# Performance work log

Measured on AMD Instinct MI355X. Metric: run time of the kernel, lower is better.

## Reference

```python
import jax, jax.numpy as jnp
from jax import lax
import numpy as np

D_MODEL = 1024
BATCH = 16
SEQ = 256
DEPTH = 4
DEC_BATCH = 2
DEC_SEQ = 1024
PAST_LEN = 512

GRID_W = 64
HEAD_DIM = 64
H_RWKV = 4
H_NA = 4
H_GQA = 8
H_GQA_KV = 2
GQA_GROUP = H_GQA // H_GQA_KV
W_RWKV = H_RWKV * HEAD_DIM
W_NA = H_NA * HEAD_DIM
W_GQA = H_GQA * HEAD_DIM
W_GQA_KV = H_GQA_KV * HEAD_DIM
LORA_W = 64
LORA_A = 64
LORA_G = 128
SHORT_CONV = 3
RWKV_IN = 3 * W_RWKV + 2 * LORA_W + 2 * LORA_A + LORA_G
NA_IN = 3 * W_NA
GQA_IN = W_GQA + 2 * W_GQA_KV
D_IN = RWKV_IN + NA_IN + GQA_IN
NA_ROWS = 8
NA_COLS = 16
Q_BLOCK = 128
ROPE_BASE = 10000.0
ROPE_FREQ = HEAD_DIM // 4
D_FF = ((8 * D_MODEL + 3 * 256 - 1) // (3 * 256)) * 256
DEEPNORM_ALPHA = (2 * DEPTH) ** 0.25
DEEPNORM_BETA = (8 * DEPTH) ** -0.25
LN_EPS = 1e-5
RMS_EPS = 1e-6
GN_EPS = 64e-5
NEG_INF = -1e30


def _layer_norm(x, w, b):
    xf = x.astype(jnp.float32)
    mu = jnp.mean(xf, -1, keepdims=True)
    var = jnp.mean(jnp.square(xf - mu), -1, keepdims=True)
    return ((xf - mu) * lax.rsqrt(var + LN_EPS) * w + b).astype(x.dtype)


def _rms_norm(x, w):
    xf = x.astype(jnp.float32)
    return (xf * lax.rsqrt(jnp.mean(xf * xf, -1, keepdims=True) + RMS_EPS) * w).astype(x.dtype)


def _axial_rope(x):
    t = jnp.arange(x.shape[1])
    inv = ROPE_BASE ** (-jnp.arange(ROPE_FREQ, dtype=jnp.float32) / ROPE_FREQ)

    def rotate(xa, pos):
        ang = pos.astype(jnp.float32)[:, None] * inv
        cos, sin = jnp.cos(ang)[None, :, None, :], jnp.sin(ang)[None, :, None, :]
        x1 = xa[..., :ROPE_FREQ].astype(jnp.float32)
        x2 = xa[..., ROPE_FREQ:].astype(jnp.float32)
        return jnp.concatenate([x1 * cos - x2 * sin, x2 * cos + x1 * sin], -1)

    half = HEAD_DIM // 2
    out = jnp.concatenate([rotate(x[..., :half], t // GRID_W), rotate(x[..., half:], t % GRID_W)], -1)
    return out.astype(x.dtype)


def _blocked_attention(q, k, v):
    b, lq, hk, g, d = q.shape
    qb = jnp.moveaxis(q.reshape(b, lq // Q_BLOCK, Q_BLOCK, hk, g, d), 1, 0)

    def block(qi):
        s = jnp.einsum('bqhgd,bkhd->bhgqk', qi, k).astype(jnp.float32) * d ** -0.5
        p = jax.nn.softmax(s, axis=-1).astype(v.dtype)
        return jnp.einsum('bhgqk,bkhd->bqhgd', p, v)

    o = lax.map(block, qb)
    return jnp.moveaxis(o, 0, 1).reshape(b, lq, hk * g * d)


def _neighbourhood_attention(q, k, v, k_ctx, v_ctx, rpb):
    b, s, h, d = q.shape
    rows = s // GRID_W
    kh = min(NA_ROWS, rows)
    qg = q.reshape(b, rows, GRID_W, h, d)
    kg = k.reshape(b, rows, GRID_W, h, d)
    vg = v.reshape(b, rows, GRID_W, h, d)
    r = jnp.arange(rows)
    row_idx = jnp.clip(r - kh // 2, 0, rows - kh)[:, None] + jnp.arange(kh)[None, :]
    kb = jnp.take(kg, row_idx, axis=1)
    vb = jnp.take(vg, row_idx, axis=1)
    col = jnp.arange(GRID_W)
    c0 = jnp.clip(col - NA_COLS // 2, 0, GRID_W - NA_COLS)
    in_win = (col[None, :] >= c0[:, None]) & (col[None, :] < c0[:, None] + NA_COLS)
    dr = row_idx - r[:, None] + NA_ROWS - 1
    dc = jnp.clip(col[None, :] - col[:, None], 1 - NA_COLS, NA_COLS - 1) + NA_COLS - 1
    bias = rpb[:, dr[:, None, :, None], dc[None, :, None, :]].astype(jnp.float32)
    scale = d ** -0.5
    s_nb = jnp.einsum('brqhd,brjchd->bhrqjc', qg, kb).astype(jnp.float32) * scale + bias
    s_nb = jnp.where(in_win[:, None, :], s_nb, NEG_INF)
    s_ctx = jnp.einsum('brqhd,bkhd->bhrqk', qg, k_ctx).astype(jnp.float32) * scale
    n_nb = kh * GRID_W
    p = jax.nn.softmax(jnp.concatenate([s_nb.reshape(b, h, rows, GRID_W, n_nb), s_ctx], -1), axis=-1)
    p = p.astype(v.dtype)
    o = (jnp.einsum('bhrqjc,brjchd->brqhd', p[..., :n_nb].reshape(b, h, rows, GRID_W, kh, GRID_W), vb)
         + jnp.einsum('bhrqk,bkhd->brqhd', p[..., n_nb:], v_ctx))
    return o.reshape(b, s, h * d)


def _short_conv(x, w):
    n = x.shape[1]
    xp = jnp.pad(x, ((0, 0), (SHORT_CONV // 2, SHORT_CONV // 2), (0, 0)))
    return sum(xp[:, j:j + n] * w[j] for j in range(SHORT_CONV))


def _wkv_scan(s0, r, w, kk, a, k, v, reverse):
    def step(s, inp):
        r_t, w_t, kk_t, a_t, k_t, v_t = inp
        sk = jnp.einsum('bhvk,bhk->bhv', s, kk_t)
        s = (s * w_t[:, :, None, :] - sk[..., None] * (a_t * kk_t)[:, :, None, :]
             + v_t[..., None] * k_t[:, :, None, :])
        return s, jnp.einsum('bhvk,bhk->bhv', s, r_t)

    xs = tuple(jnp.moveaxis(t, 1, 0) for t in (r, w, kk, a, k, v))
    s_fin, o = lax.scan(step, s0, xs, reverse=reverse)
    return s_fin, jnp.moveaxis(o, 0, 1)


def _rwkv_mix(feat, s0_f, s0_b, p):
    conv, w0, w2, a0, a2, g2, k_k, k_a, r_k, lnx_w, lnx_b = p
    b, n, _ = feat.shape
    f = _short_conv(feat, conv).astype(jnp.float32)
    o1, o2, o3 = W_RWKV, 2 * W_RWKV, 3 * W_RWKV
    o4 = o3 + 2 * LORA_W
    o5 = o4 + 2 * LORA_A
    r, k, v = f[..., :o1], f[..., o1:o2], f[..., o2:o3]
    wd = f[..., o3:o4].reshape(b, n, 2, LORA_W)
    ad = f[..., o4:o5].reshape(b, n, 2, LORA_A)
    gd = f[..., o5:]
    log_w = -jax.nn.softplus(-(w0 + jnp.einsum('bndr,drc->bndc', jnp.tanh(wd), w2))) - 0.5
    decay = jnp.exp(-jnp.exp(log_w))
    a = jax.nn.sigmoid(a0 + jnp.einsum('bndr,drc->bndc', ad, a2))
    g = jax.nn.sigmoid(gd) @ g2
    heads = lambda t: t.reshape(t.shape[:-1] + (H_RWKV, HEAD_DIM))
    kk = heads(k * k_k)
    kk = kk / jnp.maximum(jnp.sqrt(jnp.sum(kk * kk, -1, keepdims=True)), 1e-12)
    k_dir = heads(k[:, :, None, :] * (1 + (a - 1) * k_a))
    decay, a = heads(decay), heads(a)
    r_h, v_h = heads(r), heads(v)
    s_f, o_f = _wkv_scan(s0_f.astype(jnp.float32), r_h, decay[:, :, 0], kk, a[:, :, 0], k_dir[:, :, 0], v_h, False)
    s_b, o_b = _wkv_scan(s0_b.astype(jnp.float32), r_h, decay[:, :, 1], kk, a[:, :, 1], k_dir[:, :, 1], v_h, True)
    o = o_f + o_b
    mu = jnp.mean(o, -1, keepdims=True)
    var = jnp.mean(jnp.square(o - mu), -1, keepdims=True)
    o = ((o - mu) * lax.rsqrt(var + GN_EPS)).reshape(b, n, W_RWKV) * lnx_w + lnx_b
    bonus = jnp.sum(r_h * (k_dir[:, :, 0] + k_dir[:, :, 1]) * r_k, -1, keepdims=True) * v_h
    y = (o + bonus.reshape(b, n, W_RWKV)) * g
    return y.astype(feat.dtype), s_f, s_b


def _layer(x, mod, shared, cached):
    (w_in, rwkv_p, rpb, q_norm, k_norm, w_out, ln1_w, ln1_b, w_ffn_in, w_ffn_out, ln2_w, ln2_b) = shared
    shift1, scale1, gate1, shift2, scale2, gate2 = jnp.split(mod, 6, axis=-1)
    b, n = x.shape[:2]
    proj = (x * (1 + scale1) + shift1) @ w_in
    f_rwkv = proj[..., :RWKV_IN]
    f_na = proj[..., RWKV_IN:RWKV_IN + NA_IN].reshape(b, n, 3, H_NA, HEAD_DIM)
    na_q, na_k, na_v = f_na[:, :, 0], f_na[:, :, 1], f_na[:, :, 2]
    f_g = proj[..., RWKV_IN + NA_IN:]
    g_q = _rms_norm(f_g[..., :W_GQA].reshape(b, n, H_GQA, HEAD_DIM), q_norm)
    g_k = _rms_norm(f_g[..., W_GQA:W_GQA + W_GQA_KV].reshape(b, n, H_GQA_KV, HEAD_DIM), k_norm)
    g_v = f_g[..., W_GQA + W_GQA_KV:].reshape(b, n, H_GQA_KV, HEAD_DIM)
    if cached is None:
        s0 = jnp.zeros((b, H_RWKV, HEAD_DIM, HEAD_DIM), jnp.float32)
        o_rwkv, s_f, s_b = _rwkv_mix(f_rwkv, s0, s0, rwkv_p)
        o_na = _blocked_attention(na_q[:, :, :, None], na_k, na_v)
        o_g = _blocked_attention(g_q.reshape(b, n, H_GQA_KV, GQA_GROUP, HEAD_DIM), g_k, g_v)
        ctx_tensors = (jnp.stack([s_f, s_b], 1).astype(x.dtype), na_k, na_v, g_k, g_v)
    else:
        s0_f, s0_b, na_k_ctx, na_v_ctx, g_k_ctx, g_v_ctx = cached
        o_rwkv, _, _ = _rwkv_mix(f_rwkv, s0_f, s0_b, rwkv_p)
        o_na = _neighbourhood_attention(na_q, na_k, na_v, na_k_ctx, na_v_ctx, rpb)
        g_q = _axial_rope(g_q)
        g_k = _axial_rope(g_k)
        keys = jnp.concatenate([g_k_ctx.astype(g_k.dtype), g_k], 1)
        vals = jnp.concatenate([g_v_ctx.astype(g_v.dtype), g_v], 1)
        o_g = _blocked_attention(g_q.reshape(b, n, H_GQA_KV, GQA_GROUP, HEAD_DIM), keys, vals)
        ctx_tensors = None
    mix = jnp.concatenate([o_rwkv, o_na, o_g], -1) @ w_out
    x = _layer_norm(DEEPNORM_ALPHA * x + gate1 * mix, ln1_w, ln1_b)
    gate, up = jnp.split((x * (1 + scale2) + shift2) @ w_ffn_in, 2, axis=-1)
    x = _layer_norm(DEEPNORM_ALPHA * x + gate2 * ((jax.nn.silu(gate) * up) @ w_ffn_out), ln2_w, ln2_b)
    return x, ctx_tensors


def setup_inputs(seed: int = 0) -> dict:
    key = jax.random.key(seed)
    ks = iter(jax.random.split(key, 40))
    nrm = lambda shape, s=1.0: s * jax.random.normal(next(ks), shape, jnp.float32)
    D = D_MODEL
    conv_base = jnp.asarray(np.array([0.25, 0.5, 0.25], np.float32))[None, :, None]
    return {
        'x_prompt': nrm((BATCH, SEQ, D)),
        'x_sample': nrm((DEC_BATCH, DEC_SEQ, D)),
        'state_rwkv': nrm((DEC_BATCH, DEPTH, 2, H_RWKV, HEAD_DIM, HEAD_DIM), 0.5),
        'cache_na_k': nrm((DEC_BATCH, DEPTH, PAST_LEN, H_NA, HEAD_DIM)),
        'cache_na_v': nrm((DEC_BATCH, DEPTH, PAST_LEN, H_NA, HEAD_DIM)),
        'cache_gqa_k': nrm((DEC_BATCH, DEPTH, PAST_LEN, H_GQA_KV, HEAD_DIM)),
        'cache_gqa_v': nrm((DEC_BATCH, DEPTH, PAST_LEN, H_GQA_KV, HEAD_DIM)),
        'c': nrm((DEC_BATCH, D)),
        'c_ctx': nrm((D,)),
        'w_mod': nrm((DEPTH, D, 6 * D), 0.5 * D ** -0.5),
        'b_mod': nrm((DEPTH, 6 * D), 0.02),
        'w_in': nrm((DEPTH, D, D_IN), D ** -0.5),
        'rwkv_conv': conv_base + nrm((DEPTH, SHORT_CONV, RWKV_IN), 0.1),
        'rwkv_w0': nrm((DEPTH, 2, W_RWKV), 0.5),
        'rwkv_w2': nrm((DEPTH, 2, LORA_W, W_RWKV), 0.5 * LORA_W ** -0.5),
        'rwkv_a0': nrm((DEPTH, 2, W_RWKV), 0.5),
        'rwkv_a2': nrm((DEPTH, 2, LORA_A, W_RWKV), 0.5 * LORA_A ** -0.5),
        'rwkv_g2': nrm((DEPTH, LORA_G, W_RWKV), LORA_G ** -0.5),
# ... rest of the reference not shown
```

## Files before the change

### kernel.hip

```cpp
#include <hip/hip_runtime.h>
#include <hip/hip_cooperative_groups.h>
#include <cstdio>
#include <cstdint>
#include <cstring>
namespace cg = cooperative_groups;

#ifndef REPMASK
#define REPMASK 0
#endif
#ifndef SCANVAR
#define SCANVAR 0
#endif
#ifndef REPVAR
#define REPVAR 0
#endif
#ifndef MEGA
#define MEGA 1
#endif

typedef unsigned short u16;
using bf16x8 = __attribute__((ext_vector_type(8))) short;
using f32x4 = __attribute__((ext_vector_type(4))) float;
using v2f = __attribute__((ext_vector_type(2))) float;

#define NTOK 6144
#define NCTX 4096
#define DM 1024
#define DIN 2688
#define DFF 2816
#define NPH 39
#define ALPHA 1.681792830507429f
#define LOG2E 1.4426950408889634f
#define QSCALE (0.125f * LOG2E)

struct Params {
  const float* in[33];
  float *out_yp, *out_ys, *out_st, *out_nak, *out_nav, *out_gk, *out_gv;
  unsigned *bar, *wq;
  float *modp, *mod;
  u16 *winT, *woutT, *wfiT, *wfoT;
  float *X, *X1, *Y, *PROJ, *SC, *G, *BV, *OF, *OB;
  u16 *A, *MIX, *ACT;
  u16 *QNc, *KNc, *VNtc, *QGc, *KGc, *VGtc;
  u16 *QNl, *KNl, *VNtl, *QGl, *KGl, *VGtl;
  u16* loraT; float* rope;
  int never; int pad;
};

__device__ __forceinline__ u16 f2bf(float f) {
  unsigned u = __float_as_uint(f);
  u += 0x7FFFu + ((u >> 16) & 1u);
  return (u16)(u >> 16);
}
__device__ __forceinline__ unsigned pack2(float a, float b) { return (unsigned)f2bf(a) | ((unsigned)f2bf(b) << 16); }
template <int CTRL> __device__ __forceinline__ float dpp_mov(float v) {
  return __int_as_float(__builtin_amdgcn_update_dpp(0, __float_as_int(v), CTRL, 0xF, 0xF, false));
}
__device__ __forceinline__ float reduce16(float v) {
  v += dpp_mov<0xB1>(v);
  v += dpp_mov<0x4E>(v);
  v += dpp_mov<0x141>(v);
// ... 370 lines not shown
    if (it + nblk < NTOK / 4) {
      const float4* s4 = reinterpret_cast<const float4*>(LN_SRC((it + nblk) * 4 + wid));
      nv0 = s4[lane]; nv1 = s4[lane + 64]; nv2 = s4[lane + 128]; nv3 = s4[lane + 192];
    }
    float4 w4[4], b4[4], s4v[4], c4v[4];
    const float* sh = p.mod + ((size_t)(ml * 3 + modrow_of(row)) * 6 + which) * 1024;
    const float* sc = sh + 1024;
#pragma unroll
    for (int i = 0; i < 4; ++i) {
      if (MODE != 0) { w4[i] = reinterpret_cast<const float4*>(lw)[lane + 64 * i]; b4[i] = reinterpret_cast<const float4*>(lb)[lane + 64 * i]; }
      if (!fin) { s4v[i] = reinterpret_cast<const float4*>(sh)[lane + 64 * i]; c4v[i] = reinterpret_cast<const float4*>(sc)[lane + 64 * i]; }
    }
    if (MODE != 0) {
      float s = 0.f;
#pragma unroll
      for (int i = 0; i < 4; ++i) s += v[i].x + v[i].y + v[i].z + v[i].w;
      const float mu = wave_sum(s) * (1.f / 1024.f);
      float q = 0.f;
#pragma unroll
      for (int i = 0; i < 4; ++i) {
        v[i].x -= mu; v[i].y -= mu; v[i].z -= mu; v[i].w -= mu;
        q += v[i].x * v[i].x + v[i].y * v[i].y + v[i].z * v[i].z + v[i].w * v[i].w;
      }
      const float rstd = rsqrtf(wave_sum(q) * (1.f / 1024.f) + 1e-5f);
#pragma unroll
      for (int i = 0; i < 4; ++i) {
        v[i].x = v[i].x * rstd * w4[i].x + b4[i].x; v[i].y = v[i].y * rstd * w4[i].y + b4[i].y;
        v[i].z = v[i].z * rstd * w4[i].z + b4[i].z; v[i].w = v[i].w * rstd * w4[i].w + b4[i].w;
      }
    }
    float* xdst = (MODE == 1 ? p.X1 : p.X) + (size_t)row * DM;
#pragma unroll
    for (int i = 0; i < 4; ++i) reinterpret_cast<float4*>(xdst)[lane + 64 * i] = v[i];
    if (fin) {
      float* o = row < NCTX ? p.out_yp + (size_t)row * DM : p.out_ys + (size_t)(row - NCTX) * DM;
#pragma unroll
      for (int i = 0; i < 4; ++i) reinterpret_cast<float4*>(o)[lane + 64 * i] = v[i];
    } else {
      u16* adst = p.A + (size_t)row * DM;
#pragma unroll
      for (int i = 0; i < 4; ++i) {
        uint2 pk;
        pk.x = pack2(v[i].x * (1.f + c4v[i].x) + s4v[i].x, v[i].y * (1.f + c4v[i].y) + s4v[i].y);
        pk.y = pack2(v[i].z * (1.f + c4v[i].z) + s4v[i].z, v[i].w * (1.f + c4v[i].w) + s4v[i].w);
        reinterpret_cast<uint2*>(adst)[lane + 64 * i] = pk;
      }
    }
  }
#undef LN_SRC
}

#define FLD 772
#define LLD 392
__device__ void prep_phase(const Params& p, int layer, char* smem, int bid, int nblk, int tidx) {
  float* F = reinterpret_cast<float*>(smem);
  u16* LIb = reinterpret_cast<u16*>(smem + 16 * FLD * 4);
  const float* cw = p.in[12] + (size_t)layer * 3 * 1152;
  const u16* LW = p.loraT + (size_t)layer * 98304;
  for (int it = bid; it < NTOK / 16; it += nblk) {
    int tid = tidx;
    asm volatile("" : "+v"(tid));
    const int lane = tid & 63, wid = tid >> 6, fr = lane & 15, fq = lane >> 4;
    const int tok0 = it * 16;
    int b, tpos0, L;
    const bool isctx = tok0 < NCTX;
    if (isctx) { b = tok0 >> 8; tpos0 = tok0 & 255; L = 256; }
    else { const int tl = tok0 - NCTX; b = tl >> 10; tpos0 = tl & 1023; L = 1024; }
#pragma unroll 1
    for (int cg = tid; cg < 288; cg += 256) {
      const int c = cg * 4;
      const float4 w0 = *reinterpret_cast<const float4*>(cw + c);
      const float4 w1 = *reinterpret_cast<const float4*>(cw + 1152 + c);
      const float4 w2 = *reinterpret_cast<const float4*>(cw + 2304 + c);
      const float* pr = p.PROJ + (size_t)tok0 * DIN + c;
      float4 x[18];
#pragma unroll
      for (int i = 0; i < 18; ++i) {
        const int tpos = tpos0 + i - 1;
        x[i] = (tpos >= 0 && tpos < L) ? *reinterpret_cast<const float4*>(pr + (ptrdiff_t)(i - 1) * DIN) : make_float4(0.f, 0.f, 0.f, 0.f);
      }
#pragma unroll
      for (int tt = 0; tt < 16; ++tt) {
        float4 f;
        f.x = w0.x * x[tt].x + w1.x * x[tt + 1].x + w2.x * x[tt + 2].x;
        f.y = w0.y * x[tt].y + w1.y * x[tt + 1].y + w2.y * x[tt + 2].y;
        f.z = w0.z * x[tt].z + w1.z * x[tt + 1].z + w2.z * x[tt + 2].z;
        f.w = w0.w * x[tt].w + w1.w * x[tt + 1].w + w2.w * x[tt + 2].w;
        if (c < 768) { *reinterpret_cast<float4*>(F + tt * FLD + c) = f; }
        else {
          const int cc = c - 768;
          if (cc < 128) { f.x = tanhf(f.x); f.y = tanhf(f.y); f.z = tanhf(f.z); f.w = tanhf(f.w); }
          else if (cc >= 256) { f.x = sigmoidf_(f.x); f.y = sigmoidf_(f.y); f.z = sigmoidf_(f.z); f.w = sigmoidf_(f.w); }
          uint2 pk; pk.x = pack2(f.x, f.y); pk.y = pack2(f.z, f.w);
          *reinterpret_cast<uint2*>(LIb + tt * LLD + cc) = pk;
        }
      }
    }
    __syncthreads();
    f32x4 acc[5][4];
#pragma unroll
    for (int g = 0; g < 5; ++g)
#pragma unroll
      for (int nf = 0; nf < 4; ++nf) acc[g][nf] = (f32x4){0.f, 0.f, 0.f, 0.f};
#pragma unroll
    for (int g = 0; g < 4; ++g) {
      const u16* wt = LW + (size_t)g * 16384;
#pragma unroll
      for (int ks = 0; ks < 2; ++ks) {
        const bf16x8 xb = *reinterpret_cast<const bf16x8*>(LIb + fr * LLD + g * 64 + ks * 32 + fq * 8);
#pragma unroll
        for (int nf = 0; nf < 4; ++nf) {
          const bf16x8 wa = *reinterpret_cast<const bf16x8*>(wt + (size_t)(64 * wid + 16 * nf + fr) * 64 + ks * 32 + fq * 8);
          acc[g][nf] = __builtin_amdgcn_mfma_f32_16x16x32_bf16(wa, xb, acc[g][nf], 0, 0, 0);
        }
      }
      __builtin_amdgcn_sched_barrier(0);
    }
    {
      const u16* wt = LW + 65536;
#pragma unroll
      for (int ks = 0; ks < 4; ++ks) {
        const bf16x8 xb = *reinterpret_cast<const bf16x8*>(LIb + fr * LLD + 256 + ks * 32 + fq * 8);
#pragma unroll
        for (int nf = 0; nf < 4; ++nf) {
          const bf16x8 wa = *reinterpret_cast<const bf16x8*>(wt + (size_t)(64 * wid + 16 * nf + fr) * 128 + ks * 32 + fq * 8);
          acc[4][nf] = __builtin_amdgcn_mfma_f32_16x16x32_bf16(wa, xb, acc[4][nf], 0, 0, 0);
        }
        if (ks == 1) __builtin_amdgcn_sched_barrier(0);
      }
      __builtin_amdgcn_sched_barrier(0);
    }
#ifndef NO_C
    {
      const int tok = tok0 + fr;
      float ss = 0.f, bs = 0.f;
#pragma unroll
      for (int nf = 0; nf < 4; ++nf) {
        const int c0 = 64 * wid + 16 * nf + 4 * fq;
        const float4 r4 = *reinterpret_cast<const float4*>(F + fr * FLD + c0);
        const float4 k4 = *reinterpret_cast<const float4*>(F + fr * FLD + 256 + c0);
        const float4 w00 = *reinterpret_cast<const float4*>(p.in[13] + (size_t)layer * 512 + c0);
        const float4 w01 = *reinterpret_cast<const float4*>(p.in[13] + (size_t)layer * 512 + 256 + c0);
        const float4 a00 = *reinterpret_cast<const float4*>(p.in[15] + (size_t)layer * 512 + c0);
        const float4 a01 = *reinterpret_cast<const float4*>(p.in[15] + (size_t)layer * 512 + 256 + c0);
        const float4 kkw = *reinterpret_cast<const float4*>(p.in[18] + (size_t)layer * 256 + c0);
        const float4 kaw = *reinterpret_cast<const float4*>(p.in[19] + (size_t)layer * 256 + c0);
        const float4 rkw = *reinterpret_cast<const float4*>(p.in[20] + (size_t)layer * 256 + c0);
        const float rr[4] = {r4.x, r4.y, r4.z, r4.w}, kk_[4] = {k4.x, k4.y, k4.z, k4.w};
        const float w0a[4] = {w00.x, w00.y, w00.z, w00.w}, w0b[4] = {w01.x, w01.y, w01.z, w01.w};
        const float a0a[4] = {a00.x, a00.y, a00.z, a00.w}, a0b[4] = {a01.x, a01.y, a01.z, a01.w};
        const float kkw_[4] = {kkw.x, kkw.y, kkw.z, kkw.w}, kaw_[4] = {kaw.x, kaw.y, kaw.z, kaw.w}, rkw_[4] = {rkw.x, rkw.y, rkw.z, rkw.w};
#pragma unroll
        for (int r = 0; r < 4; ++r) {
          {
            const float z = -(w0a[r] + acc[0][nf][r]);
            const float sp = fmaxf(z, 0.f) + log1pf(__expf(-fabsf(z)));
            acc[0][nf][r] = __expf(-__expf(-sp - 0.5f));
          }
          {
            const float z = -(w0b[r] + acc[1][nf][r]);
            const float sp = fmaxf(z, 0.f) + log1pf(__expf(-fabsf(z)));
            acc[1][nf][r] = __expf(-__expf(-sp - 0.5f));
          }
          const float av0 = sigmoidf_(a0a[r] + acc[2][nf][r]);
          const float av1 = sigmoidf_(a0b[r] + acc[3][nf][r]);
          acc[2][nf][r] = av0; acc[3][nf][r] = av1;
          const float k = kk_[r];
          const float kq = k * kkw_[r];
          ss += kq * kq;
          const float kd0 = k * (1.f + (av0 - 1.f) * kaw_[r]);
          const float kd1 = k * (1.f + (av1 - 1.f) * kaw_[r]);
          bs += rr[r] * (kd0 + kd1) * rkw_[r];
        }
        __builtin_amdgcn_sched_barrier(0);
      }
      ss += __shfl_xor(ss, 16); ss += __shfl_xor(ss, 32);
      bs += __shfl_xor(bs, 16); bs += __shfl_xor(bs, 32);
      const float inrm = 1.f / fmaxf(sqrtf(ss), 1e-12f);
#pragma unroll
      for (int nf = 0; nf < 4; ++nf) {
        const int c0 = 64 * wid + 16 * nf + 4 * fq, n0 = 16 * nf + 4 * fq;
        const float4 r4 = *reinterpret_cast<const float4*>(F + fr * FLD + c0);
        const float4 k4 = *reinterpret_cast<const float4*>(F + fr * FLD + 256 + c0);
        const float4 v4 = *reinterpret_cast<const float4*>(F + fr * FLD + 512 + c0);
        const float4 kkw = *reinterpret_cast<const float4*>(p.in[18] + (size_t)layer * 256 + c0);
        const float4 kaw = *reinterpret_cast<const float4*>(p.in[19] + (size_t)layer * 256 + c0);
        const float kk_[4] = {k4.x, k4.y, k4.z, k4.w}, kkw_[4] = {kkw.x, kkw.y, kkw.z, kkw.w}, kaw_[4] = {kaw.x, kaw.y, kaw.z, kaw.w};
        float* sc = p.SC + ((size_t)(tok * 4 + wid) * 9) * 64 + n0;
        float kn[4], kd0[4], kd1[4];
#pragma unroll
        for (int r = 0; r < 4; ++r) {
          kn[r] = kk_[r] * kkw_[r] * inrm;
          kd0[r] = kk_[r] * (1.f + (acc[2][nf][r] - 1.f) * kaw_[r]);
          kd1[r] = kk_[r] * (1.f + (acc[3][nf][r] - 1.f) * kaw_[r]);
        }
        *reinterpret_cast<float4*>(sc) = r4;
        *reinterpret_cast<float4*>(sc + 64) = make_float4(kn[0], kn[1], kn[2], kn[3]);
        *reinterpret_cast<float4*>(sc + 128) = v4;
        *reinterpret_cast<float4*>(sc + 192) = make_float4(acc[0][nf][0], acc[0][nf][1], acc[0][nf][2], acc[0][nf][3]);
        *reinterpret_cast<float4*>(sc + 256) = make_float4(acc[2][nf][0] * kn[0], acc[2][nf][1] * kn[1], acc[2][nf][2] * kn[2], acc[2][nf][3] * kn[3]);
        *reinterpret_cast<float4*>(sc + 320) = make_float4(kd0[0], kd0[1], kd0[2], kd0[3]);
        *reinterpret_cast<float4*>(sc + 384) = make_float4(acc[1][nf][0], acc[1][nf][1], acc[1][nf][2], acc[1][nf][3]);
        *reinterpret_cast<float4*>(sc + 448) = make_float4(acc[3][nf][0] * kn[0], acc[3][nf][1] * kn[1], acc[3][nf][2] * kn[2], acc[3][nf][3] * kn[3]);
        *reinterpret_cast<float4*>(sc + 512) = make_float4(kd1[0], kd1[1], kd1[2], kd1[3]);
        *reinterpret_cast<float4*>(p.G + (size_t)tok * 256 + c0) = make_float4(acc[4][nf][0], acc[4][nf][1], acc[4][nf][2], acc[4][nf][3]);
        *reinterpret_cast<float4*>(p.BV + (size_t)tok * 256 + c0) = make_float4(bs * v4.x, bs * v4.y, bs * v4.z, bs * v4.w);
        __builtin_amdgcn_sched_barrier(0);
      }
    }
#endif
#ifndef NO_D
    const int c = tid;
#pragma unroll
    for (int half = 0; half < 2; ++half) {
      float vv[8];
#pragma unroll
      for (int t8 = 0; t8 < 8; ++t8) {
        const int tt = half * 8 + t8, tok = tok0 + tt;
        const float* pr = p.PROJ + (size_t)tok * DIN + 1152 + c;
        const float q = pr[0], k = pr[256], v = pr[512];
        vv[t8] = v;
        if (isctx) {
          const size_t oi = ((size_t)(b * 4 + layer) * 256 + tpos0 + tt) * 256 + c;
          p.out_nak[oi] = k; p.out_nav[oi] = v;
          p.QNc[(size_t)tok * 256 + c] = f2bf(q * QSCALE);
          p.KNc[(size_t)(b * 4 + (c >> 6)) * 16384 + kf_off(tpos0 + tt, c & 63)] = f2bf(k);
        } else {
          p.QNl[(size_t)(tok - NCTX) * 256 + c] = f2bf(q * QSCALE);
          p.KNl[((size_t)((layer * 2 + b) * 4 + (c >> 6))) * 98304 + kf_off(512 + tpos0 + tt, c & 63)] = f2bf(k);
        }
      }
      if (isctx) pack44_store(p.VNtc + (size_t)(b * 4 + (c >> 6)) * 16384, tpos0 + half * 8, c & 63, vv);
      else pack44_store(p.VNtl + ((size_t)((layer * 2 + b) * 4 + (c >> 6))) * 98304, 512 + tpos0 + half * 8, c & 63, vv);
    }
    {
      const float qn = p.in[24][(size_t)layer * 64 + lane], kn = p.in[25][(size_t)layer * 64 + lane];
      const int fi = lane & 15;
#pragma unroll
      for (int half = 0; half < 2; ++half) {
        float vv[8];
#pragma unroll
        for (int t8 = 0; t8 < 8; ++t8) {
          const int tt = half * 8 + t8, tok = tok0 + tt, tpos = tpos0 + tt;
          const float* pr = p.PROJ + (size_t)tok * DIN + 1920;
          float cs = 1.f, sn = 0.f;
          if (!isctx) {
            const int pos = (lane < 32) ? (tpos >> 6) : (tpos & 63);
            const float2 t2 = *reinterpret_cast<const float2*>(p.rope + (size_t)(pos * 16 + fi) * 2);
            cs = t2.x; sn = t2.y;
            if ((lane & 16) == 0) sn = -sn;
          }
#pragma unroll
          for (int hh = 0; hh < 2; ++hh) {
            float q = pr[hh * 256 + c];
            const float ms = wave_sum(q * q) * (1.f / 64.f);
            q = q * rsqrtf(ms + 1e-6f) * qn;
            if (!isctx) { const float qp = __shfl_xor(q, 16); q = q * cs + qp * sn; }
            if (isctx) p.QGc[(size_t)tok * 512 + hh * 256 + c] = f2bf(q * QSCALE);
            else p.QGl[(size_t)(tok - NCTX) * 512 + hh * 256 + c] = f2bf(q * QSCALE);
          }
          if (wid < 2) {
            float k = pr[512 + c];
            const float ms = wave_sum(k * k) * (1.f / 64.f);
            k = k * rsqrtf(ms + 1e-6f) * kn;
            if (isctx) {
              p.out_gk[((size_t)(b * 4 + layer) * 256 + tpos) * 128 + c] = k;
              p.KGc[(size_t)(b * 2 + (c >> 6)) * 16384 + kf_off(tpos, c & 63)] = f2bf(k);
            } else {
              const float kp = __shfl_xor(k, 16); k = k * cs + kp * sn;
              p.KGl[((size_t)((layer * 2 + b) * 2 + (c >> 6))) * 98304 + kf_off(512 + tpos, c & 63)] = f2bf(k);
            }
          } else {
            const int cv = c - 128;
            const float v = pr[640 + cv];
            vv[t8] = v;
            if (isctx) p.out_gv[((size_t)(b * 4 + layer) * 256 + tpos) * 128 + cv] = v;
          }
        }
        if (wid >= 2) {
          const int cv = c - 128;
          if (isctx) pack44_store(p.VGtc + (size_t)(b * 2 + (cv >> 6)) * 16384, tpos0 + half * 8, cv & 63, vv);
          else pack44_store(p.VGtl + ((size_t)((layer * 2 + b) * 2 + (cv >> 6))) * 98304, 512 + tpos0 + half * 8, cv & 63, vv);
        }
      }
    }
#endif
    __syncthreads();
  }
}

#define ATT_LOAD(KF, VF, CI) { \
    const int ci_ = min((CI), nt - 1); \
    int kb_; \
    if (ci_ < nd) kb_ = ci_ * 32; \
    else { const int e_ = ci_ - nd; const int j_ = (ncc == 2) ? (e_ >> 1) : e_; const int cc_ = cc0 + ((ncc == 2) ? (e_ & 1) : 0); kb_ = 512 + (rb + j_) * 64 + cc_ * 32; } \
    const u16* kp_ = Kb + (size_t)(kb_ >> 4) * 1024 + lane * 8; \
    KF##00 = *reinterpret_cast<const bf16x8*>(kp_); \
    KF##01 = *reinterpret_cast<const bf16x8*>(kp_ + 512); \
    KF##10 = *reinterpret_cast<const bf16x8*>(kp_ + 1024); \
    KF##11 = *reinterpret_cast<const bf16x8*>(kp_ + 1536); \
    const u16* vp_ = Vt + (size_t)(kb_ >> 5) * 2048 + lane * 8; \
    VF##0 = *reinterpret_cast<const bf16x8*>(vp_); \
    VF##1 = *reinterpret_cast<const bf16x8*>(vp_ + 512); \
    VF##2 = *reinterpret_cast<const bf16x8*>(vp_ + 1024); \
    VF##3 = *reinterpret_cast<const bf16x8*>(vp_ + 1536); }

#define ATT_PV(DT, VV) { \
    o[DT][0] *= alpha; o[DT][1] *= alpha; o[DT][2] *= alpha; o[DT][3] *= alpha; \
    o[DT] = __builtin_amdgcn_mfma_f32_16x16x32_bf16(VV, pf.v, o[DT], 0, 0, 0); }

#define ATT_COMPUTE(KF, VF, CI) { \
    const int ci_ = (CI); \
    f32x4 s0 = (f32x4){0.f, 0.f, 0.f, 0.f}, s1 = (f32x4){0.f, 0.f, 0.f, 0.f}; \
    s0 = __builtin_amdgcn_mfma_f32_16x16x32_bf16(KF##00, qf0, s0, 0, 0, 0); \
    s0 = __builtin_amdgcn_mfma_f32_16x16x32_bf16(KF##01, qf1, s0, 0, 0, 0); \
    s1 = __builtin_amdgcn_mfma_f32_16x16x32_bf16(KF##10, qf0, s1, 0, 0, 0); \
    s1 = __builtin_amdgcn_mfma_f32_16x16x32_bf16(KF##11, qf1, s1, 0, 0, 0); \
    float sv[8] = {s0[0], s0[1], s0[2], s0[3], s1[0], s1[1], s1[2], s1[3]}; \
    bool ok[8]; \
    _Pragma("unroll") for (int e = 0; e < 8; ++e) ok[e] = true; \
    if (ci_ >= nd) { \
      const int e_ = ci_ - nd; const int j_ = (ncc == 2) ? (e_ >> 1) : e_; const int cc_ = cc0 + ((ncc == 2) ? (e_ & 1) : 0); \
      const int dr_ = rb + j_ - grow + 7; \
      const int cq = cq0 + fr, c0 = min(max(cq - 8, 0), 48); \
      _Pragma("unroll") for (int e = 0; e < 8; ++e) { \
        const int ck = cc_ * 32 + 16 * (e >> 2) + 4 * fq + (e & 3); \
        ok[e] = (ck >= c0) && (ck < c0 + 16); \
        const int dc = min(max(ck - cq, -15), 15) + 15; \
        const float bias = rpb[dr_ * 31 + dc] * LOG2E; \
        sv[e] = ok[e] ? sv[e] + bias : -1e30f; \
      } \
    } \
    float mx = fmaxf(fmaxf(fmaxf(sv[0], sv[1]), fmaxf(sv[2], sv[3])), fmaxf(fmaxf(sv[4], sv[5]), fmaxf(sv[6], sv[7]))); \
    mx = fmaxf(mx, __shfl_xor(mx, 16)); \
    mx = fmaxf(mx, __shfl_xor(mx, 32)); \
    const float mn = fmaxf(m, mx); \
    const float alpha = exp2f(m - mn); \
    m = mn; \
    float ps = 0.f; \
// ... 69 lines not shown
  for (int pass_ = 0; pass_ < (lat ? 2 : 1); ++pass_) {
  int var_ = pass_ ? SCANVAR : 0;
  asm volatile("" : "+v"(var_)); var_ = __builtin_amdgcn_readfirstlane(var_);
#else
  const int var_ = 0;
#endif
  for (int ch = 0; ch < nch; ++ch) {
    if (ch + 1 < nch && var_ != 3) gload(ch + 1);
    const float* cb = cbuf + (ch & 1) * 6144;
    float osel = 0.f;
    float4 r4, kk4, w4, ak4, kd4; float vv;
    SC_LD(r4, kk4, vv, w4, ak4, kd4, 0)
    float ovp = 0.f;
    if (var_ != 2)
#pragma unroll 8
    for (int tt = 0; tt < 16; ++tt) {
      float4 r4n, kk4n, w4n, ak4n, kd4n; float vvn;
      SC_LD(r4n, kk4n, vvn, w4n, ak4n, kd4n, tt + 1)
      v2f p = S01 * (v2f){kk4.x, kk4.y};
      p = S23 * (v2f){kk4.z, kk4.w} + p;
      float sk = p.x + p.y;
      sk += dpp_mov<0xB1>(sk);  ovp += dpp_mov<0xB1>(ovp);
      sk += dpp_mov<0x4E>(sk);  ovp += dpp_mov<0x4E>(ovp);
      sk += dpp_mov<0x141>(sk); ovp += dpp_mov<0x141>(ovp);
      sk += dpp_mov<0x140>(sk); ovp += dpp_mov<0x140>(ovp);
      osel = (j == tt - 1) ? ovp : osel;
      const v2f vv2 = (v2f){vv, vv}, sk2 = (v2f){sk, sk};
      v2f t01 = (v2f){kd4.x, kd4.y} * vv2; t01 = t01 - (v2f){ak4.x, ak4.y} * sk2;
      v2f t23 = (v2f){kd4.z, kd4.w} * vv2; t23 = t23 - (v2f){ak4.z, ak4.w} * sk2;
      S01 = S01 * (v2f){w4.x, w4.y} + t01;
      S23 = S23 * (v2f){w4.z, w4.w} + t23;
      v2f q = S01 * (v2f){r4.x, r4.y};
      q = S23 * (v2f){r4.z, r4.w} + q;
      ovp = q.x + q.y;
      r4 = r4n; kk4 = kk4n; w4 = w4n; ak4 = ak4n; kd4 = kd4n; vv = vvn;
    }
    ovp = reduce16(ovp);
    osel = (j == 15) ? ovp : osel;
    if (var_ == 0) {
      const int st = ch * 16 + j, t = dir == 0 ? st : L - 1 - st;
      odst[(size_t)(seqbase + t) * 256 + h * 64 + row] = osel;
    } else asm volatile("" :: "v"(osel), "v"(S01), "v"(S23));
    if (ch + 1 < nch && var_ != 3) lstore((ch + 1) & 1);
    asm volatile("s_waitcnt lgkmcnt(0)" ::: "memory");
    __builtin_amdgcn_s_barrier();
  }
#if SCANVAR
  }
#endif
  if (!lat) *reinterpret_cast<float4*>(p.out_st + ((((size_t)(b * 4 + layer) * 2 + dir) * 4 + h) * 64 + row) * 64 + 4 * j) = make_float4(S01.x, S01.y, S23.x, S23.y);
  __syncthreads();
}

__device__ void mixer_phase(const Params& p, int layer, char* smem, int tidx0) {
  int* slot = reinterpret_cast<int*>(smem + 60 * 1024);
  bool first = true;
  for (;;) {
    int tidx = tidx0;
    asm volatile("" : "+v"(tidx));
    const int tid = tidx, wid = tid >> 6;
    __syncthreads();
    if (tid == 0) *slot = first ? (int)blockIdx.x : (int)(gridDim.x + atomicAdd(&p.wq[layer], 1u));
    first = false;
    __syncthreads();
    int it = *slot;
    if (it >= 1728) break;
    const bool is_scan = (it < 64) || (it >= 448 && it < 960);
#if REPMASK
    if ((p.pad == 1 && !is_scan) || (p.pad == 2 && is_scan) || ((p.pad == 3 || p.pad == 5 || p.pad == 6) && !(it < 64)) || (p.pad == 4 && !(it >= 64 && it < 320))) continue;
#endif
    if (is_scan) {
      const bool lat = it < 64;
      const int si = lat ? it : it - 448;
#ifndef NO_SCAN
      scan_item(p, layer, smem, lat, si / 32, (si / 8) % 4, (si / 4) % 2, si % 4, tidx);
#endif
      continue;
    }
    const u16 *Q, *Kb, *Vt; u16* out; int ldq, ldk, ldv, ndense, grow = 0, cq0 = 0; bool na = false;
    const float* rpb = p.in[23];
    if (it < 320) {
      it -= 64;
      const int b = it / 128, qh = (it / 16) % 8, qt = it % 16, kvh = qh >> 2;
      const int q0 = b * 1024 + qt * 64 + wid * 16;
      Q = p.QGl + (size_t)q0 * 512 + qh * 64; ldq = 512;
      Kb = p.KGl + (size_t)((layer * 2 + b) * 2 + kvh) * 98304; ldk = 0;
      Vt = p.VGtl + (size_t)((layer * 2 + b) * 2 + kvh) * 98304; ldv = 0; ndense = 1536;
      out = p.MIX + (size_t)(NCTX + q0) * DM + 512 + qh * 64;
    } else if (it < 448) {
      it -= 320;
      const int b = it / 64, h = (it / 16) % 4, r = it % 16;
      const int q0 = b * 1024 + r * 64 + wid * 16;
      Q = p.QNl + (size_t)q0 * 256 + h * 64; ldq = 256;
      Kb = p.KNl + (size_t)((layer * 2 + b) * 4 + h) * 98304; ldk = 0;
      Vt = p.VNtl + (size_t)((layer * 2 + b) * 4 + h) * 98304; ldv = 0; ndense = 512;
      rpb = p.in[23] + (size_t)(layer * 4 + h) * 15 * 31; grow = r; cq0 = wid * 16; na = true;
      out = p.MIX + (size_t)(NCTX + q0) * DM + 256 + h * 64;
    } else if (it < 1472) {
      it -= 960;
      const int b = it / 32, qh = (it / 4) % 8, qt = it % 4, kvh = qh >> 2;
      const int q0 = b * 256 + qt * 64 + wid * 16;
      Q = p.QGc + (size_t)q0 * 512 + qh * 64; ldq = 512;
      Kb = p.KGc + (size_t)(b * 2 + kvh) * 16384; ldk = 0;
      Vt = p.VGtc + (size_t)(b * 2 + kvh) * 16384; ldv = 0; ndense = 256;
      out = p.MIX + (size_t)q0 * DM + 512 + qh * 64;
    } else {
      it -= 1472;
      const int b = it / 16, h = (it / 4) % 4, qt = it % 4;
      const int q0 = b * 256 + qt * 64 + wid * 16;
      Q = p.QNc + (size_t)q0 * 256 + h * 64; ldq = 256;
      Kb = p.KNc + (size_t)(b * 4 + h) * 16384; ldk = 0;
      Vt = p.VNtc + (size_t)(b * 4 + h) * 16384; ldv = 0; ndense = 256;
      out = p.MIX + (size_t)q0 * DM + 256 + h * 64;
    }
#ifndef NO_ATT
    attn_wave(Q, ldq, Kb, ldk, Vt, ldv, ndense, na, rpb, grow, cq0, out, DM, tidx);
#endif
  }
}

__device__ void rwkv_fin_phase(const Params& p, int layer, int bid, int nblk, int tidx) {
  const int tid = tidx;
  const float lw = p.in[21][(size_t)layer * 256 + tid], lb = p.in[22][(size_t)layer * 256 + tid];
  for (int t4 = bid; t4 < NTOK / 4; t4 += nblk) {
    float of[4], ob[4], bv[4], gg[4];
#pragma unroll
    for (int u = 0; u < 4; ++u) {
      const size_t i = (size_t)(t4 * 4 + u) * 256 + tid;
      of[u] = p.OF[i]; ob[u] = p.OB[i]; bv[u] = p.BV[i]; gg[u] = p.G[i];
    }
#pragma unroll
    for (int u = 0; u < 4; ++u) {
      const float o = of[u] + ob[u];
      const float mu = wave_sum(o) * (1.f / 64.f);
      const float d = o - mu;
      const float var = wave_sum(d * d) * (1.f / 64.f);
      const float y = (d * rsqrtf(var + 64e-5f) * lw + lb + bv[u]) * gg[u];
      p.MIX[(size_t)(t4 * 4 + u) * DM + tid] = f2bf(y);
    }
  }
}

#ifndef ONLY_PH
#define ONLY_PH -1
#endif
#define PH_EN(x) (ONLY_PH < 0 || ONLY_PH == (x))
__device__ __forceinline__ void run_phase(const Params& p, int ph, char* smem, int bid, int nblk, int tidx) {
  if (ph == 0) { if (PH_EN(0)) setup_phase(p, smem, bid, nblk, tidx); return; }
  if (ph == 1) { if (PH_EN(1)) modreduce_phase(p, bid, nblk, tidx); return; }
  if (ph == 2) { if (PH_EN(2)) ln_phase<0>(p, 0, bid, nblk, tidx); return; }
  const int layer = (ph - 3) / 9, s = (ph - 3) % 9;
  switch (s) {
    case 0: if (PH_EN(3)) gemm_phase<EPI_PROJ, 256, 3>(p, layer, p.A, p.winT + (size_t)layer * DIN * DM, DIN, DM, smem, bid, nblk, tidx); break;
    case 1: if (PH_EN(4)) prep_phase(p, layer, smem, bid, nblk, tidx); break;
    case 2: if (PH_EN(5)) mixer_phase(p, layer, smem, tidx); break;
    case 3: if (PH_EN(6)) rwkv_fin_phase(p, layer, bid, nblk, tidx); break;
    case 4: if (PH_EN(7)) gemm_phase<EPI_OUT, 192, 3>(p, layer, p.MIX, p.woutT + (size_t)layer * DM * DM, DM, DM, smem, bid, nblk, tidx); break;
    case 5: if (PH_EN(8)) ln_phase<1>(p, layer, bid, nblk, tidx); break;
    case 6: if (PH_EN(9)) gemm_phase<EPI_FFI, 192, 3>(p, layer, p.A, p.wfiT + (size_t)layer * 2 * DFF * DM, 2 * DFF, DM, smem, bid, nblk, tidx); break;
    case 7: if (PH_EN(10)) gemm_phase<EPI_FFO, 192, 3>(p, layer, p.ACT, p.wfoT + (size_t)layer * DM * DFF, DM, DFF, smem, bid, nblk, tidx); break;
    default: if (PH_EN(11)) ln_phase<2>(p, layer, bid, nblk, tidx); break;
  }
}

__global__ void __launch_bounds__(256, 2) fwd_kernel(Params p, int ph0, int ph1, int usebar) {
  __shared__ __attribute__((aligned(16))) char smem[73728 + 16];
  const int bid = blockIdx.x, nblk = gridDim.x;
  XcdBarrier xb;
  if (usebar && p.never) cg::this_grid().sync();
  if (usebar) {
    if (threadIdx.x == 0) *reinterpret_cast<uint4*>(smem + 73728) = make_uint4(0u, 0u, 0u, 0u);
    __syncthreads();
    xb = xcd_barrier_post(p.bar, (volatile LAS unsigned*)(smem + 73728));
  }
  for (int ph = ph0; ph < ph1; ++ph) {
    int tidx = threadIdx.x;
    asm volatile("" : "+v"(tidx));
    run_phase(p, ph, smem, bid, nblk, tidx);
#if REPMASK
    {
      const int slot_ = ph < 3 ? 9 + ph : (ph - 3) % 9;
      if ((REPMASK >> slot_) & 1) {
        if (usebar) xcd_barrier(xb);
        Params p2 = p; p2.wq = p.wq + 4; p2.pad = REPVAR;
        if (REPVAR >= 5) { p2.OF = p.PROJ; p2.OB = p.PROJ; p2.out_st = p.PROJ + 4000000; p2.MIX = (u16*)(p.PROJ + 8000000); }
        run_phase(p2, ph, smem, bid, nblk, tidx);
      }
    }
#endif
    if (usebar && ph + 1 < ph1) xcd_barrier(xb);
  }
}

static inline size_t al256(size_t x) { return (x + 255) & ~(size_t)255; }

extern "C" void kernel_launch(void* const* d_in, const int* in_sizes, int n_in, void* d_out, int out_size, void* d_ws, size_t ws_size,
                              hipStream_t stream) {
  Params p;
  memset(&p, 0, sizeof(p));
  for (int i = 0; i < 33; ++i) p.in[i] = (const float*)d_in[i];
  float* o = (float*)d_out;
  p.out_yp = o; o += 4194304;
  p.out_ys = o; o += 2097152;
  p.out_st = o; o += 2097152;
  p.out_nak = o; o += 4194304;
  p.out_nav = o; o += 4194304;
  p.out_gk = o; o += 2097152;
  p.out_gv = o;
  char* w = (char*)d_ws; size_t off = 0;
  auto take = [&](size_t bytes) { char* r = w + off; off += al256(bytes); return r; };
  p.bar = (unsigned*)take(16384);
  p.wq = p.bar + 3584;
  p.modp = (float*)take((size_t)4 * 32 * 3 * 6144 * 4);
  p.mod = (float*)take((size_t)4 * 3 * 6144 * 4);
  p.winT = (u16*)take((size_t)4 * DIN * DM * 2);
  p.woutT = (u16*)take((size_t)4 * DM * DM * 2);
  p.wfiT = (u16*)take((size_t)4 * 2 * DFF * DM * 2);
  p.wfoT = (u16*)take((size_t)4 * DM * DFF * 2);
  p.X = (float*)take((size_t)NTOK * DM * 4);
  p.PROJ = (float*)take((size_t)NTOK * DIN * 4);
  p.X1 = p.PROJ;
  p.Y = p.PROJ + (size_t)NTOK * DM;
  p.SC = (float*)take((size_t)NTOK * 4 * 9 * 64 * 4);
  p.ACT = (u16*)p.SC;
  p.G = (float*)take((size_t)NTOK * 256 * 4);
  p.BV = (float*)take((size_t)NTOK * 256 * 4);
  p.OF = (float*)take((size_t)NTOK * 256 * 4);
  p.OB = (float*)take((size_t)NTOK * 256 * 4);
  p.A = (u16*)take((size_t)NTOK * DM * 2);
  p.MIX = (u16*)take((size_t)NTOK * DM * 2);
  p.QNc = (u16*)take((size_t)NCTX * 256 * 2);
  p.KNc = (u16*)take((size_t)NCTX * 256 * 2);
  p.VNtc = (u16*)take((size_t)NCTX * 256 * 2);
  p.QGc = (u16*)take((size_t)NCTX * 512 * 2);
  p.KGc = (u16*)take((size_t)NCTX * 128 * 2);
  p.VGtc = (u16*)take((size_t)NCTX * 128 * 2);
  p.QNl = (u16*)take((size_t)2048 * 256 * 2);
  p.KNl = (u16*)take((size_t)4 * 2 * 1536 * 256 * 2);
  p.VNtl = (u16*)take((size_t)4 * 2 * 1536 * 256 * 2);
  p.QGl = (u16*)take((size_t)2048 * 512 * 2);
  p.KGl = (u16*)take((size_t)4 * 2 * 1536 * 128 * 2);
  p.VGtl = (u16*)take((size_t)4 * 2 * 1536 * 128 * 2);
  p.loraT = (u16*)take((size_t)4 * 98304 * 2);
// ... 24 lines not shown
```

Baseline: 2.373 ms.

## Vectorize NA/GQA q/k preprocessing per token group and rework phase replay harness

Rewrites the NA and GQA query/key preprocessing in the prep phase. Each thread now handles 8 contiguous channels of one token, using float4 loads, packed bf16 stores, and DPP reductions for RMSNorm and the rotary partner swap, in place of per-channel scalar loads with wave-wide reductions and shuffles. Value handling keeps the old per-channel loop but reads only the V columns. The aim is fewer scattered PROJ reads and narrow stores, and cheaper reductions. The replay/debug mechanism is also replaced by a REPSLOT/PREPVAR scheme, which stays inactive by default.

```diff
diff --git a/kernel.hip b/kernel.hip
--- a/kernel.hip
+++ b/kernel.hip
@@ -7,6 +7,12 @@
 
 #ifndef REPMASK
 #define REPMASK 0
+#endif
+#ifndef REPSLOT
+#define REPSLOT -1
+#endif
+#ifndef PREPVAR
+#define PREPVAR 0
 #endif
 #ifndef SCANVAR
 #define SCANVAR 0
@@ -483,7 +489,8 @@
 
 #define FLD 772
 #define LLD 392
-__device__ void prep_phase(const Params& p, int layer, char* smem, int bid, int nblk, int tidx) {
+__device__ void prep_phase(const Params& p, int layer, char* smem, int bid, int nblk, int tidx, int rep) {
+  const int pv_ = rep ? PREPVAR : 0;
   float* F = reinterpret_cast<float*>(smem);
   u16* LIb = reinterpret_cast<u16*>(smem + 16 * FLD * 4);
   const float* cw = p.in[12] + (size_t)layer * 3 * 1152;
@@ -533,6 +540,7 @@
     for (int g = 0; g < 5; ++g)
 #pragma unroll
       for (int nf = 0; nf < 4; ++nf) acc[g][nf] = (f32x4){0.f, 0.f, 0.f, 0.f};
+    if (pv_ != 2 && pv_ != 3) {
 #pragma unroll
     for (int g = 0; g < 4; ++g) {
       const u16* wt = LW + (size_t)g * 16384;
@@ -561,6 +569,8 @@
       }
       __builtin_amdgcn_sched_barrier(0);
     }
+    }
+    if (pv_ != 2 && pv_ != 3) {
 #ifndef NO_C
     {
       const int tok = tok0 + fr;
@@ -640,82 +650,105 @@
       }
     }
 #endif
+    }
+    if (pv_ != 1) {
 #ifndef NO_D
+    {
+      const int tok = tid >> 4, g8 = tid & 15, tokg = tok0 + tok, tpos = tpos0 + tok;
+      const int tkey = isctx ? tpos : 512 + tpos;
+      const float* pr = p.PROJ + (size_t)tokg * DIN;
+#pragma unroll
+      for (int hh = 0; hh < 2; ++hh) {
+        const int g = g8 + 16 * hh, c0 = g * 8, hd = c0 >> 6, d0 = c0 & 63;
+        const float4 qa = *reinterpret_cast<const float4*>(pr + 1152 + c0), qb = *reinterpret_cast<const float4*>(pr + 1152 + c0 + 4);
+        const float4 ka = *reinterpret_cast<const float4*>(pr + 1408 + c0), kb2 = *reinterpret_cast<const float4*>(pr + 1408 + c0 + 4);
+        const float qv[8] = {qa.x * QSCALE, qa.y * QSCALE, qa.z * QSCALE, qa.w * QSCALE, qb.x * QSCALE, qb.y * QSCALE, qb.z * QSCALE, qb.w * QSCALE};
+        const float kv[8] = {ka.x, ka.y, ka.z, ka.w, kb2.x, kb2.y, kb2.z, kb2.w};
+        if (isctx) {
+          float* ok = p.out_nak + ((size_t)(b * 4 + layer) * 256 + tpos) * 256 + c0;
+          *reinterpret_cast<float4*>(ok) = ka; *reinterpret_cast<float4*>(ok + 4) = kb2;
+          pack8_store(p.QNc + (size_t)tokg * 256 + c0, qv);
+          pack8_store(p.KNc + (size_t)(b * 4 + hd) * 16384 + kf_off(tkey, d0), kv);
+        } else {
+          pack8_store(p.QNl + (size_t)(tokg - NCTX) * 256 + c0, qv);
+          pack8_store(p.KNl + ((size_t)((layer * 2 + b) * 4 + hd)) * 98304 + kf_off(tkey, d0), kv);
+        }
+      }
+#pragma unroll
+      for (int hh = 0; hh < 5; ++hh) {
+        const bool isk = (hh == 4);
+        const int g = isk ? g8 : g8 + 16 * hh, d0 = (g & 7) * 8, hd = g >> 3;
+        const float* src = pr + (isk ? 2432 : 1920) + g * 8;
+        const float4 xa = *reinterpret_cast<const float4*>(src), xb = *reinterpret_cast<const float4*>(src + 4);
+        const float* nw = (isk ? p.in[25] : p.in[24]) + (size_t)layer * 64 + d0;
+        const float4 na = *reinterpret_cast<const float4*>(nw), nb = *reinterpret_cast<const float4*>(nw + 4);
+        float x[8] = {xa.x, xa.y, xa.z, xa.w, xb.x, xb.y, xb.z, xb.w};
+        const float nrm[8] = {na.x, na.y, na.z, na.w, nb.x, nb.y, nb.z, nb.w};
+        float ss = 0.f;
+#pragma unroll
+        for (int e = 0; e < 8; ++e) ss += x[e] * x[e];
+        ss += dpp_mov<0xB1>(ss); ss += dpp_mov<0x4E>(ss); ss += dpp_mov<0x141>(ss);
+        const float rs = rsqrtf(ss * (1.f / 64.f) + 1e-6f);
+#pragma unroll
+        for (int e = 0; e < 8; ++e) x[e] = x[e] * rs * nrm[e];
+        if (isk && isctx) {
+          float* ok = p.out_gk + ((size_t)(b * 4 + layer) * 256 + tpos) * 128 + g * 8;
+          *reinterpret_cast<float4*>(ok) = make_float4(x[0], x[1], x[2], x[3]);
+          *reinterpret_cast<float4*>(ok + 4) = make_float4(x[4], x[5], x[6], x[7]);
+        }
+        if (!isctx) {
+          const int pos = (d0 < 32) ? (tpos >> 6) : (tpos & 63);
+          const float4* rt = reinterpret_cast<const float4*>(p.rope + (size_t)(pos * 16 + (d0 & 15)) * 2);
+          const float4 r0 = rt[0], r1 = rt[1], r2 = rt[2], r3 = rt[3];
+          const float cs[8] = {r0.x, r0.z, r1.x, r1.z, r2.x, r2.z, r3.x, r3.z};
+          const float sn[8] = {r0.y, r0.w, r1.y, r1.w, r2.y, r2.w, r3.y, r3.w};
+          const float sg = (d0 & 16) ? 1.f : -1.f;
+#pragma unroll
+          for (int e = 0; e < 8; ++e) { const float pe = dpp_mov<0x4E>(x[e]); x[e] = x[e] * cs[e] + sg * pe * sn[e]; }
+        }
+        if (!isk) {
+#pragma unroll
+          for (int e = 0; e < 8; ++e) x[e] *= QSCALE;
+          if (isctx) pack8_store(p.QGc + (size_t)tokg * 512 + g * 8, x);
+          else pack8_store(p.QGl + (size_t)(tokg - NCTX) * 512 + g * 8, x);
+        } else {
+          if (isctx) pack8_store(p.KGc + (size_t)(b * 2 + hd) * 16384 + kf_off(tkey, d0), x);
+          else pack8_store(p.KGl + ((size_t)((layer * 2 + b) * 2 + hd)) * 98304 + kf_off(tkey, d0), x);
+        }
+      }
+    }
     const int c = tid;
 #pragma unroll
     for (int half = 0; half < 2; ++half) {
       float vv[8];
 #pragma unroll
       for (int t8 = 0; t8 < 8; ++t8) {
-        const int tt = half * 8 + t8, tok = tok0 + tt;
-        const float* pr = p.PROJ + (size_t)tok * DIN + 1152 + c;
-        const float q = pr[0], k = pr[256], v = pr[512];
+        const int tt = half * 8 + t8, tokn = tok0 + tt;
+        const float v = p.PROJ[(size_t)tokn * DIN + 1664 + c];
         vv[t8] = v;
-        if (isctx) {
-          const size_t oi = ((size_t)(b * 4 + layer) * 256 + tpos0 + tt) * 256 + c;
-          p.out_nak[oi] = k; p.out_nav[oi] = v;
-          p.QNc[(size_t)tok * 256 + c] = f2bf(q * QSCALE);
-          p.KNc[(size_t)(b * 4 + (c >> 6)) * 16384 + kf_off(tpos0 + tt, c & 63)] = f2bf(k);
-        } else {
-          p.QNl[(size_t)(tok - NCTX) * 256 + c] = f2bf(q * QSCALE);
-          p.KNl[((size_t)((layer * 2 + b) * 4 + (c >> 6))) * 98304 + kf_off(512 + tpos0 + tt, c & 63)] = f2bf(k);
-        }
+        if (isctx) p.out_nav[((size_t)(b * 4 + layer) * 256 + tpos0 + tt) * 256 + c] = v;
       }
       if (isctx) pack44_store(p.VNtc + (size_t)(b * 4 + (c >> 6)) * 16384, tpos0 + half * 8, c & 63, vv);
       else pack44_store(p.VNtl + ((size_t)((layer * 2 + b) * 4 + (c >> 6))) * 98304, 512 + tpos0 + half * 8, c & 63, vv);
     }
-    {
-      const float qn = p.in[24][(size_t)layer * 64 + lane], kn = p.in[25][(size_t)layer * 64 + lane];
-      const int fi = lane & 15;
+    if (wid >= 2) {
+      const int cv = c - 128;
 #pragma unroll
       for (int half = 0; half < 2; ++half) {
         float vv[8];
 #pragma unroll
         for (int t8 = 0; t8 < 8; ++t8) {
-          const int tt = half * 8 + t8, tok = tok0 + tt, tpos = tpos0 + tt;
-          const float* pr = p.PROJ + (size_t)tok * DIN + 1920;
-          float cs = 1.f, sn = 0.f;
-          if (!isctx) {
-            const int pos = (lane < 32) ? (tpos >> 6) : (tpos & 63);
-            const float2 t2 = *reinterpret_cast<const float2*>(p.rope + (size_t)(pos * 16 + fi) * 2);
-            cs = t2.x; sn = t2.y;
-            if ((lane & 16) == 0) sn = -sn;
-          }
-#pragma unroll
-          for (int hh = 0; hh < 2; ++hh) {
-            float q = pr[hh * 256 + c];
-            const float ms = wave_sum(q * q) * (1.f / 64.f);
-            q = q * rsqrtf(ms + 1e-6f) * qn;
-            if (!isctx) { const float qp = __shfl_xor(q, 16); q = q * cs + qp * sn; }
-            if (isctx) p.QGc[(size_t)tok * 512 + hh * 256 + c] = f2bf(q * QSCALE);
-            else p.QGl[(size_t)(tok - NCTX) * 512 + hh * 256 + c] = f2bf(q * QSCALE);
-          }
-          if (wid < 2) {
-            float k = pr[512 + c];
-            const float ms = wave_sum(k * k) * (1.f / 64.f);
-            k = k * rsqrtf(ms + 1e-6f) * kn;
-            if (isctx) {
-              p.out_gk[((size_t)(b * 4 + layer) * 256 + tpos) * 128 + c] = k;
-              p.KGc[(size_t)(b * 2 + (c >> 6)) * 16384 + kf_off(tpos, c & 63)] = f2bf(k);
-            } else {
-              const float kp = __shfl_xor(k, 16); k = k * cs + kp * sn;
-              p.KGl[((size_t)((layer * 2 + b) * 2 + (c >> 6))) * 98304 + kf_off(512 + tpos, c & 63)] = f2bf(k);
-            }
-          } else {
-            const int cv = c - 128;
-            const float v = pr[640 + cv];
-            vv[t8] = v;
-            if (isctx) p.out_gv[((size_t)(b * 4 + layer) * 256 + tpos) * 128 + cv] = v;
-          }
-        }
-        if (wid >= 2) {
-          const int cv = c - 128;
-          if (isctx) pack44_store(p.VGtc + (size_t)(b * 2 + (cv >> 6)) * 16384, tpos0 + half * 8, cv & 63, vv);
-          else pack44_store(p.VGtl + ((size_t)((layer * 2 + b) * 2 + (cv >> 6))) * 98304, 512 + tpos0 + half * 8, cv & 63, vv);
-        }
-      }
-    }
-#endif
+          const int tt = half * 8 + t8, tokn = tok0 + tt;
+          const float v = p.PROJ[(size_t)tokn * DIN + 2560 + cv];
+          vv[t8] = v;
+          if (isctx) p.out_gv[((size_t)(b * 4 + layer) * 256 + tpos0 + tt) * 128 + cv] = v;
+        }
+        if (isctx) pack44_store(p.VGtc + (size_t)(b * 2 + (cv >> 6)) * 16384, tpos0 + half * 8, cv & 63, vv);
+        else pack44_store(p.VGtl + ((size_t)((layer * 2 + b) * 2 + (cv >> 6))) * 98304, 512 + tpos0 + half * 8, cv & 63, vv);
+      }
+    }
+#endif
+    }
     __syncthreads();
   }
 }
@@ -891,7 +924,8 @@
   __syncthreads();
 }
 
-__device__ void mixer_phase(const Params& p, int layer, char* smem, int tidx0) {
+__device__ void mixer_phase(const Params& p, int layer_wq, char* smem, int tidx0) {
+  const int layer = layer_wq & 3;
   int* slot = reinterpret_cast<int*>(smem + 60 * 1024);
   bool first = true;
   for (;;) {
@@ -899,7 +933,7 @@
     asm volatile("" : "+v"(tidx));
     const int tid = tidx, wid = tid >> 6;
     __syncthreads();
-    if (tid == 0) *slot = first ? (int)blockIdx.x : (int)(gridDim.x + atomicAdd(&p.wq[layer], 1u));
+    if (tid == 0) *slot = first ? (int)blockIdx.x : (int)(gridDim.x + atomicAdd(&p.wq[layer_wq], 1u));
     first = false;
     __syncthreads();
     int it = *slot;
@@ -984,15 +1018,15 @@
 #define ONLY_PH -1
 #endif
 #define PH_EN(x) (ONLY_PH < 0 || ONLY_PH == (x))
-__device__ __forceinline__ void run_phase(const Params& p, int ph, char* smem, int bid, int nblk, int tidx) {
+__device__ __forceinline__ void run_phase(const Params& p, int ph, char* smem, int bid, int nblk, int tidx, int rep = 0) {
   if (ph == 0) { if (PH_EN(0)) setup_phase(p, smem, bid, nblk, tidx); return; }
   if (ph == 1) { if (PH_EN(1)) modreduce_phase(p, bid, nblk, tidx); return; }
   if (ph == 2) { if (PH_EN(2)) ln_phase<0>(p, 0, bid, nblk, tidx); return; }
   const int layer = (ph - 3) / 9, s = (ph - 3) % 9;
   switch (s) {
     case 0: if (PH_EN(3)) gemm_phase<EPI_PROJ, 256, 3>(p, layer, p.A, p.winT + (size_t)layer * DIN * DM, DIN, DM, smem, bid, nblk, tidx); break;
-    case 1: if (PH_EN(4)) prep_phase(p, layer, smem, bid, nblk, tidx); break;
-    case 2: if (PH_EN(5)) mixer_phase(p, layer, smem, tidx); break;
+    case 1: if (PH_EN(4)) prep_phase(p, layer, smem, bid, nblk, tidx, rep); break;
+    case 2: if (PH_EN(5)) mixer_phase(p, layer + 4 * rep, smem, tidx); break;
     case 3: if (PH_EN(6)) rwkv_fin_phase(p, layer, bid, nblk, tidx); break;
     case 4: if (PH_EN(7)) gemm_phase<EPI_OUT, 192, 3>(p, layer, p.MIX, p.woutT + (size_t)layer * DM * DM, DM, DM, smem, bid, nblk, tidx); break;
     case 5: if (PH_EN(8)) ln_phase<1>(p, layer, bid, nblk, tidx); break;
@@ -1012,22 +1046,17 @@
     __syncthreads();
     xb = xcd_barrier_post(p.bar, (volatile LAS unsigned*)(smem + 73728));
   }
-  for (int ph = ph0; ph < ph1; ++ph) {
+  int ph = ph0, rep = 0;
+  while (ph < ph1) {
     int tidx = threadIdx.x;
     asm volatile("" : "+v"(tidx));
-    run_phase(p, ph, smem, bid, nblk, tidx);
-#if REPMASK
-    {
-      const int slot_ = ph < 3 ? 9 + ph : (ph - 3) % 9;
-      if ((REPMASK >> slot_) & 1) {
-        if (usebar) xcd_barrier(xb);
-        Params p2 = p; p2.wq = p.wq + 4; p2.pad = REPVAR;
-        if (REPVAR >= 5) { p2.OF = p.PROJ; p2.OB = p.PROJ; p2.out_st = p.PROJ + 4000000; p2.MIX = (u16*)(p.PROJ + 8000000); }
-        run_phase(p2, ph, smem, bid, nblk, tidx);
-      }
-    }
-#endif
-    if (usebar && ph + 1 < ph1) xcd_barrier(xb);
+    run_phase(p, ph, smem, bid, nblk, tidx, rep);
+#if REPSLOT >= 0
+    if (((ph < 3 ? 9 + ph : (ph - 3) % 9) == REPSLOT) && rep == 0) rep = 1; else { rep = 0; ++ph; }
+#else
+    ++ph;
+#endif
+    if (usebar && ph < ph1) xcd_barrier(xb);
   }
 }
 
```

Result: faster. 2.288 ms (-3.6%).
